# Performance work log

Hardware: AMD Instinct MI355X
Metric: run time of the kernel (lower is better)

## Reference

```python
"""Hybrid decoder trunk: DEPTH post-norm (DeepNorm) layers, each made of a parallel-branch
token-mixer sub-layer followed by a conv-gated MLP sub-layer.

Token-mixer sub-layer (all branches read the same residual stream x, which is the
output of the previous LayerNorm):
  one combined input projection x @ w_in whose columns are partitioned into
    MoBA q/k/v (8 heads x 64), dilated-attention q/k/v (12 heads x 64 in 3 dilation
    groups), short-conv B / C / h (512 channels) and 3 per-channel gate logits (3 x D).
  A: MoBA block-sparse causal attention (block 256, top-3 past blocks + own block, gathered).
  B: short gated causal depthwise conv  y = B * conv3(C * h).
  C: LongNet dilated sliding-window attention, groups (128,1), (512,4), (2048,16),
     group outputs combined per position with weights proportional to their softmax
     denominators (softmax over the groups' log-sum-exp).
  Each branch is projected to D_MODEL, merged with sigmoid gates, then one output projection.
Channel mixer: SwiGLU MLP with a causal depthwise width-3 conv after the up-projection.
Residual: x <- LayerNorm(alpha * x + sublayer(x)), alpha = (2*DEPTH)^(1/4).
No positional encoding (NoPE).

Input  x: (BATCH, SEQ, D_MODEL) float32.  Output: (BATCH, SEQ, D_MODEL).
"""
import jax, jax.numpy as jnp
from jax import lax
import numpy as np

D_MODEL = 1024
BATCH = 2
SEQ = 8192
DEPTH = 2

HEAD_DIM = 64
MOBA_HEADS = 8
MOBA_BLOCK = 256
MOBA_TOPK = 3
MOBA_QCHUNK = 128
MOBA_W = MOBA_HEADS * HEAD_DIM
DIL_GROUPS = ((128, 1), (512, 4), (2048, 16))
DIL_HEADS_PER_GROUP = 4
DIL_HEADS = DIL_HEADS_PER_GROUP * len(DIL_GROUPS)
DIL_W = DIL_HEADS * HEAD_DIM
DIL_OUT_W = DIL_HEADS_PER_GROUP * HEAD_DIM
CONV_WIDTH = 512
CONV_K = 3
N_BRANCH = 3
SPLIT_SIZES = (MOBA_W, MOBA_W, MOBA_W, DIL_W, DIL_W, DIL_W,
               CONV_WIDTH, CONV_WIDTH, CONV_WIDTH, N_BRANCH * D_MODEL)
IN_COLS = sum(SPLIT_SIZES)
D_FF = 2816
FFN_CONV_K = 3
DN_ALPHA = (2 * DEPTH) ** 0.25
DN_BETA = (8 * DEPTH) ** -0.25
LN_EPS = 1e-5


def layer_norm(x, g, b):
    xf = x.astype(jnp.float32)
    mu = jnp.mean(xf, axis=-1, keepdims=True)
    var = jnp.mean(jnp.square(xf - mu), axis=-1, keepdims=True)
    return ((xf - mu) * lax.rsqrt(var + LN_EPS)).astype(x.dtype) * g + b


def causal_dwconv(u, w):
    """Causal depthwise conv over positions. u: (B,S,C), w: (K,C); y_t = sum_j w_j u_{t-j}."""
    k = w.shape[0]
    s = u.shape[1]
    up = jnp.pad(u, ((0, 0), (k - 1, 0), (0, 0)))
    y = up[:, k - 1:k - 1 + s] * w[0]
    for j in range(1, k):
        y = y + up[:, k - 1 - j:k - 1 - j + s] * w[j]
    return y


def moba_attention(q, k, v):
    """MoBA causal attention. q,k,v: (B,S,H,Dh) -> (B,S,H*Dh)."""
    b, s, h, dh = q.shape
    nb = -(-s // MOBA_BLOCK)
    sp = nb * MOBA_BLOCK
    pad = ((0, 0), (0, sp - s), (0, 0), (0, 0))
    q, k, v = (jnp.pad(t, pad).transpose(0, 2, 1, 3) for t in (q, k, v))
    kb = k.reshape(b, h, nb, MOBA_BLOCK, dh)
    vb = v.reshape(b, h, nb, MOBA_BLOCK, dh)
    scale = HEAD_DIM ** -0.5
    kmean = jnp.mean(kb, axis=3)
    gate = jnp.einsum('bhsd,bhnd->bhsn', q, kmean).astype(jnp.float32)
    q_blk = jnp.arange(sp) // MOBA_BLOCK
    past = jnp.arange(nb)[None, :] < q_blk[:, None]
    gate = jnp.where(past, gate, -jnp.inf)
    n_sel = max(1, min(MOBA_TOPK, nb - 1))
    _, sel = lax.top_k(gate, n_sel)
    sel_valid = sel < q_blk[:, None]

    nc = sp // MOBA_QCHUNK
    qc_len = MOBA_QCHUNK

    def to_chunks(t):
        t = t.reshape(b, h, nc, qc_len, *t.shape[3:])
        return jnp.moveaxis(t, 2, 0)

    bi = jnp.arange(b)[:, None, None, None]
    hi = jnp.arange(h)[None, :, None, None]
    n_g = n_sel * MOBA_BLOCK

    def chunk_attn(args):
        qc, selc, validc, c = args
        q_pos = c * qc_len + jnp.arange(qc_len)
        blk = (c * qc_len) // MOBA_BLOCK
        kg = kb[bi, hi, selc]
        vg = vb[bi, hi, selc]
        ko = lax.dynamic_index_in_dim(kb, blk, axis=2, keepdims=False)
        vo = lax.dynamic_index_in_dim(vb, blk, axis=2, keepdims=False)
        s_sel = jnp.einsum('bhqd,bhqknd->bhqkn', qc, kg).astype(jnp.float32) * scale
        s_sel = jnp.where(validc[..., None], s_sel, -jnp.inf).reshape(b, h, qc_len, n_g)
        s_own = jnp.einsum('bhqd,bhnd->bhqn', qc, ko).astype(jnp.float32) * scale
        k_pos = blk * MOBA_BLOCK + jnp.arange(MOBA_BLOCK)
        s_own = jnp.where(k_pos[None, :] <= q_pos[:, None], s_own, -jnp.inf)
        p = jax.nn.softmax(jnp.concatenate([s_sel, s_own], axis=-1), axis=-1).astype(v.dtype)
        p_sel = p[..., :n_g].reshape(b, h, qc_len, n_sel, MOBA_BLOCK)
        return (jnp.einsum('bhqkn,bhqknd->bhqd', p_sel, vg)
                + jnp.einsum('bhqn,bhnd->bhqd', p[..., n_g:], vo))

    out = lax.map(chunk_attn, (to_chunks(q), to_chunks(sel), to_chunks(sel_valid),
                               jnp.arange(nc)))
    out = jnp.moveaxis(out, 0, 2).reshape(b, h, sp, dh)[:, :, :s]
    return out.transpose(0, 2, 1, 3).reshape(b, s, h * dh)


def dilated_group_attention(q, k, v, window, dilation):
    """Causal dilated sliding window: query t attends t - m*dilation, m = 0..window/dilation.
    q,k,v: (B,S,Hg,Dh) -> out (B,S,Hg,Dh), lse (B,S,Hg)."""
    b, s, h, dh = q.shape
    span = window // dilation
    blk = span
    l = s // dilation
    nb = -(-l // blk)
    lp = nb * blk
    scale = HEAD_DIM ** -0.5

    def split(t):
        t = t.reshape(b, l, dilation, h, dh).transpose(0, 2, 3, 1, 4)
        return jnp.pad(t, ((0, 0), (0, 0), (0, 0), (0, lp - l), (0, 0)))

    def band(t):
        tb = t.reshape(b, dilation, h, nb, blk, dh)
        prev = jnp.pad(tb, ((0, 0), (0, 0), (0, 0), (1, 0), (0, 0), (0, 0)))[:, :, :, :-1]
        return jnp.concatenate([prev, tb], axis=4)

    qs, ks, vs = split(q), split(k), split(v)
    qb = qs.reshape(b, dilation, h, nb, blk, dh)
    kb, vb = band(ks), band(vs)
    sc = jnp.einsum('brhnqd,brhnkd->brhnqk', qb, kb).astype(jnp.float32) * scale
    q_pos = jnp.arange(nb)[:, None, None] * blk + jnp.arange(blk)[None, :, None]
    k_pos = jnp.arange(nb)[:, None, None] * blk - blk + jnp.arange(2 * blk)[None, None, :]
    dist = q_pos - k_pos
    mask = (dist >= 0) & (dist <= span) & (k_pos >= 0)
    sc = jnp.where(mask, sc, -jnp.inf)
    lse = jax.nn.logsumexp(sc, axis=-1)
    p = jnp.exp(sc - lse[..., None]).astype(v.dtype)
    o = jnp.einsum('brhnqk,brhnkd->brhnqd', p, vb)

    def merge(t):
        t = t.reshape(b, dilation, h, lp, *t.shape[5:])[:, :, :, :l]
        t = jnp.moveaxis(t, 3, 1)
        return t.reshape(b, s, h, *t.shape[4:])

    return merge(o), merge(lse)


def dilated_mixture(q, k, v):
    """q,k,v: (B,S,DIL_HEADS,Dh) -> (B,S,DIL_OUT_W); groups combined by softmax denominators."""
    b, s = q.shape[:2]
    outs, lses = [], []
    for g, (window, dilation) in enumerate(DIL_GROUPS):
        hs = slice(g * DIL_HEADS_PER_GROUP, (g + 1) * DIL_HEADS_PER_GROUP)
        o, lse = dilated_group_attention(q[:, :, hs], k[:, :, hs], v[:, :, hs], window, dilation)
        outs.append(o)
        lses.append(lse)
    wts = jax.nn.softmax(jnp.stack(lses, axis=0), axis=0).astype(q.dtype)
    out = jnp.einsum('gbsh,gbshd->bshd', wts, jnp.stack(outs, axis=0))
    return out.reshape(b, s, DIL_OUT_W)


def mixer_sublayer(x, w_in, w_short_conv, w_moba_proj, w_dil_proj, w_conv_proj, w_mix_out):
    b, s, _ = x.shape
    split_points = tuple(int(i) for i in np.cumsum(SPLIT_SIZES)[:-1])
    qa, ka, va, qd, kd, vd, b_gate, c_gate, hc, gate_logits = jnp.split(
        x @ w_in, split_points, axis=-1)
    heads = lambda t, n: t.reshape(b, s, n, HEAD_DIM)
    y_moba = moba_attention(heads(qa, MOBA_HEADS), heads(ka, MOBA_HEADS), heads(va, MOBA_HEADS))
    y_conv = b_gate * causal_dwconv(c_gate * hc, w_short_conv)
    y_dil = dilated_mixture(heads(qd, DIL_HEADS), heads(kd, DIL_HEADS), heads(vd, DIL_HEADS))
    gates = jax.nn.sigmoid(gate_logits).reshape(b, s, N_BRANCH, D_MODEL)
    merged = (gates[:, :, 0] * (y_moba @ w_moba_proj)
              + gates[:, :, 1] * (y_conv @ w_conv_proj)
              + gates[:, :, 2] * (y_dil @ w_dil_proj))
    return merged @ w_mix_out


def conv_ffn_sublayer(x, w_up, w_ffn_conv, b_ffn_conv, w_down):
    u = causal_dwconv(x @ w_up, w_ffn_conv) + b_ffn_conv
    gate, val = jnp.split(u, 2, axis=-1)
    return (jax.nn.silu(gate) * val) @ w_down


def setup_inputs(seed: int = 0) -> dict:
    key = jax.random.key(seed)
    ks = jax.random.split(key, 16)
    nrm = lambda k, shape, sc: jax.random.normal(k, shape, jnp.float32) * sc
    L = DEPTH
    return {
        "x": nrm(ks[0], (BATCH, SEQ, D_MODEL), 1.0),
        "w_in": nrm(ks[1], (L, D_MODEL, IN_COLS), D_MODEL ** -0.5),
        "w_short_conv": nrm(ks[2], (L, CONV_K, CONV_WIDTH), CONV_K ** -0.5),
        "w_moba_proj": nrm(ks[3], (L, MOBA_W, D_MODEL), MOBA_W ** -0.5),
        "w_dil_proj": nrm(ks[4], (L, DIL_OUT_W, D_MODEL), DIL_OUT_W ** -0.5),
        "w_conv_proj": nrm(ks[5], (L, CONV_WIDTH, D_MODEL), CONV_WIDTH ** -0.5),
        "w_mix_out": nrm(ks[6], (L, D_MODEL, D_MODEL), DN_BETA * D_MODEL ** -0.5),
        "ln1_g": 1.0 + nrm(ks[7], (L, D_MODEL), 0.02),
        "ln1_b": nrm(ks[8], (L, D_MODEL), 0.02),
        "w_up": nrm(ks[9], (L, D_MODEL, 2 * D_FF), D_MODEL ** -0.5),
        "w_ffn_conv": nrm(ks[10], (L, FFN_CONV_K, 2 * D_FF), FFN_CONV_K ** -0.5),
        "b_ffn_conv": nrm(ks[11], (L, 2 * D_FF), 0.02),
        "w_down": nrm(ks[12], (L, D_FF, D_MODEL), DN_BETA * D_FF ** -0.5),
        "ln2_g": 1.0 + nrm(ks[13], (L, D_MODEL), 0.02),
        "ln2_b": nrm(ks[14], (L, D_MODEL), 0.02),
    }


def reference(x, w_in, w_short_conv, w_moba_proj, w_dil_proj, w_conv_proj, w_mix_out,
              ln1_g, ln1_b, w_up, w_ffn_conv, b_ffn_conv, w_down, ln2_g, ln2_b):
    for l in range(DEPTH):
        mix = mixer_sublayer(x, w_in[l], w_short_conv[l], w_moba_proj[l], w_dil_proj[l],
                             w_conv_proj[l], w_mix_out[l])
        x = layer_norm(DN_ALPHA * x + mix, ln1_g[l], ln1_b[l])
        ffn = conv_ffn_sublayer(x, w_up[l], w_ffn_conv[l], b_ffn_conv[l], w_down[l])
        x = layer_norm(DN_ALPHA * x + ffn, ln2_g[l], ln2_b[l])
    return x
```

## Files before the change

kernel.hip:

```cpp
#include <hip/hip_runtime.h>
#include <hip/hip_cooperative_groups.h>
#include <cstdio>
#include <cstdint>
namespace cg = cooperative_groups;

#define LAS __attribute__((address_space(3)))
#define GAS __attribute__((address_space(1)))
typedef unsigned short bf16_t;
typedef short bf16x8 __attribute__((ext_vector_type(8)));
typedef short s16x4 __attribute__((ext_vector_type(4)));
typedef float f32x4 __attribute__((ext_vector_type(4)));
typedef float f32x16 __attribute__((ext_vector_type(16)));
typedef unsigned u32x4 __attribute__((ext_vector_type(4)));
typedef unsigned u32x2 __attribute__((ext_vector_type(2)));
typedef float f32x2_t __attribute__((ext_vector_type(2)));
typedef __bf16 bf16x2_t __attribute__((ext_vector_type(2)));

constexpr int M_TOK = 16384, SEQ = 8192, DM = 1024, INC = 8448, DFF = 2816, DFF2 = 5632;
constexpr float LN_EPS = 1e-5f;
constexpr float DN_ALPHA = 1.41421356237f;
constexpr int NPH_LAYER = 11, NPH = 2 * NPH_LAYER;

constexpr size_t MiB = 1u << 20;
constexpr size_t W_IN = 1 * MiB;
// ... 195 lines not shown
                    const size_t off = (size_t)row * 1024 + u.c0 + bj * HALF + wc * 32 + 8 * fq;
                    const f32x4 b0 = *(const f32x4*)(base + off), b1 = *(const f32x4*)(base + off + 4);
                    *(f32x4*)(out + off) = b0 * DN_ALPHA + acc[ai][bj][m][0];
                    *(f32x4*)(out + off + 4) = b1 * DN_ALPHA + acc[ai][bj][m][1];
                }
            }
    }
};

struct SchedSimple {
    int nM, nN, G, c; const char* A; size_t a_tile; const char* B; size_t b_tile; unsigned ldb; bf16_t* O; int ldc;
    __device__ __forceinline__ bool next(int i, GUnit& u) const {
        const long L = (long)i * G + c; if (L >= (long)nM * nN) return false;
        int pm, pn; tile_order((int)L, nM, nN, pm, pn);
        u.A = A + (size_t)pm * a_tile; u.B = B + (size_t)pn * b_tile; u.ldb = ldb; u.O = O; u.ldc = ldc; u.r0 = pm * 256; u.c0 = pn * 256; return true;
    }
};
struct SchedIN {
    int G, c; const char* xb; const char* wt; unsigned char* ws;
    __device__ __forceinline__ bool next(int i, GUnit& u) const {
        const long L = (long)i * G + c; if (L >= 1344) return false;
        if (L < 1024) {
            int pm, pn; tile_order((int)L, 64, 16, pm, pn);
            const int wtile = pn < 4 ? pn : (pn < 10 ? pn + 2 : pn + 5);
            u.A = xb + (size_t)pm * 256 * 2048; u.B = wt + (size_t)wtile * 256 * 2048; u.ldb = 2048; u.r0 = pm * 256;
            size_t sec; int ct, ldc = 512;
            if (wtile < 2) { sec = B_QA; ct = wtile; }
            else if (wtile < 4) { sec = B_KA; ct = wtile - 2; }
            else if (wtile < 9) { sec = B_QD; ct = wtile - 6; ldc = 768; }
            else if (wtile < 12) { sec = B_KD; ct = wtile - 9; ldc = 768; }
            else if (wtile < 17) { sec = B_BC; ct = wtile - 15; }
            else if (wtile < 19) { sec = B_CC; ct = wtile - 17; }
            else { sec = B_HH; ct = wtile - 19; }
            u.O = (bf16_t*)(ws + sec); u.ldc = ldc; u.c0 = ct * 256;
        } else {
            const int v = (int)L - 1024, sub = v >> 6, it = v & 63;
            u.ldc = 16384; u.c0 = it * 256;
            if (sub < 2) {
                u.A = wt + (size_t)(1024 + 256 * sub) * 2048; u.B = xb + (size_t)it * 256 * 2048; u.ldb = 2048; u.O = (bf16_t*)(ws + B_VTA); u.r0 = 256 * sub;
            } else {
                const int g = sub - 2, r = 1 << (2 * g), b = it >> 5, idx = it & 31, per = 32 >> (2 * g), rho = idx / per, p0 = (idx % per) * 256;
                u.A = wt + (size_t)(3072 + 256 * g) * 2048; u.B = xb + (size_t)(b * SEQ + p0 * r + rho) * 2048; u.ldb = 2048u * (unsigned)r;
                u.O = (bf16_t*)(ws + B_VTD); u.r0 = 256 * g;
            }
        }
        return true;
    }
};

struct EpiFfn {
    const float* wf; const float* bfc; bf16_t* H; LAS float* bnd; bool dry;
    __device__ __forceinline__ void operator()(const f32x4 (&acc)[2][2][4][2], const GUnit& u, int wr, int wc, int fr, int fq) const {
        if (dry) return;
        const int lane = fq * 16 + fr;
        const int it = u.ldc;
        const int tmax = SEQ - 254 * it;
        const bool zero_halo = (it == 0) && (wr == 0);
        const int colloc = wc * 32 + 8 * fq;
        if (fr >= 14) {
#pragma unroll
            for (int ai = 0; ai < 2; ++ai)
#pragma unroll
                for (int bj = 0; bj < 2; ++bj)
#pragma unroll
                    for (int n = 0; n < 2; ++n)
                        *(LAS f32x4*)(bnd + ((ai * 2 + wr) * 2 + (fr - 14)) * 256 + bj * 128 + colloc + 4 * n) = acc[ai][bj][3][n];
        }
        asm volatile("s_waitcnt lgkmcnt(0)" ::: "memory");
        __builtin_amdgcn_s_barrier();
        asm volatile("" ::: "memory");
        const int src1 = (lane & 48) | ((fr + 15) & 15), src2 = (lane & 48) | ((fr + 14) & 15);
#pragma unroll
        for (int n = 0; n < 2; ++n) {
            const int gcol = u.c0 + colloc + 4 * n;
            f32x4 w[2][3], bb[2];
#pragma unroll
            for (int bj = 0; bj < 2; ++bj) {
#pragma unroll
                for (int j = 0; j < 3; ++j) w[bj][j] = *(const f32x4*)(wf + j * DFF2 + bj * DFF + gcol);
                bb[bj] = *(const f32x4*)(bfc + bj * DFF + gcol);
            }
#pragma unroll
            for (int ai = 0; ai < 2; ++ai) {
                const int gidx = ai * 2 + wr;
                f32x4 pr1[2], pr2[2];
#pragma unroll
                for (int bj = 0; bj < 2; ++bj) {
                    if (gidx > 0) {
                        pr1[bj] = *(const LAS f32x4*)(bnd + ((gidx - 1) * 2 + 1) * 256 + bj * 128 + colloc + 4 * n);
                        pr2[bj] = *(const LAS f32x4*)(bnd + ((gidx - 1) * 2 + (fr & 1)) * 256 + bj * 128 + colloc + 4 * n);
                    } else { pr1[bj] = (f32x4){0.f, 0.f, 0.f, 0.f}; pr2[bj] = (f32x4){0.f, 0.f, 0.f, 0.f}; }
                }
#pragma unroll
                for (int m = 0; m < 4; ++m) {
                    f32x4 o[2];
#pragma unroll
                    for (int bj = 0; bj < 2; ++bj) {
                        f32x4 cur = acc[ai][bj][m][n];
                        if (ai == 0 && m == 0) { if (zero_halo && fr < 2) cur = (f32x4){0.f, 0.f, 0.f, 0.f}; }
                        f32x4 c1, c2;
#pragma unroll
                        for (int e = 0; e < 4; ++e) { c1[e] = __shfl(cur[e], src1); c2[e] = __shfl(cur[e], src2); }
                        const f32x4 p1 = (fr >= 1) ? c1 : pr1[bj], p2 = (fr >= 2) ? c2 : pr2[bj];
                        o[bj] = w[bj][0] * cur + w[bj][1] * p1 + w[bj][2] * p2 + bb[bj];
                        pr1[bj] = c1; pr2[bj] = c2;
                    }
                    const int rl = ai * HALF + wr * 64 + m * 16 + fr;
                    if (rl >= 2 && (rl - 2) < tmax) {
                        float hv[4];
#pragma unroll
                        for (int e = 0; e < 4; ++e) hv[e] = o[0][e] * fast_sigmoid(o[0][e]) * o[1][e];
                        u32x2 pk; pk.x = cvtpk(hv[0], hv[1]); pk.y = cvtpk(hv[2], hv[3]);
                        *(u32x2*)(H + (size_t)(u.r0 + rl - 2) * DFF + gcol) = pk;
                    }
                }
            }
        }
    }
};
struct SchedFfn {
    int G, c; const char* xb; const char* wt;
    __device__ __forceinline__ bool next(int i, GUnit& u) const {
        const long L = (long)i * G + c; if (L >= 66 * 22) return false;
        int pm, pn; tile_order((int)L, 66, 22, pm, pn);
        const int b = pm / 33, it = pm % 33;
        u.A = xb + ((long)(b * SEQ + 254 * it) - 2) * 2048; u.B = wt + (size_t)pn * 256 * 2048; u.ldb = 2048; u.O = nullptr; u.ldc = it; u.r0 = b * SEQ + 254 * it; u.c0 = pn * 128;
        return true;
    }
};
}

__device__ __forceinline__ int crow(int r, int hi) { return (r & 3) + 8 * (r >> 2) + 4 * hi; }
struct AttnSt { f32x16 o0, o1; float m, l; };
struct Frags { bf16x8 k[4]; s16x4 v0[4]; s16x4 v1[4]; };

__device__ __forceinline__ void load_frags(Frags& f, const bf16_t* kp, const bf16_t* v0p, const bf16_t* v1p) {
#pragma unroll
    for (int d0 = 0; d0 < 4; ++d0) f.k[d0] = *(const bf16x8*)(kp + 16 * d0);
#pragma unroll
    for (int j = 0; j < 4; ++j) { f.v0[j] = *(const s16x4*)(v0p + 8 * j); f.v1[j] = *(const s16x4*)(v1p + 8 * j); }
}
#define CAT8(a, b) (bf16x8){a[0], a[1], a[2], a[3], b[0], b[1], b[2], b[3]}
__device__ __forceinline__ void attn_step(AttnSt& st, const bf16x8 (&qf)[4], const Frags& f, int kvbase, int hi, int lo_b, int hi_b) {
    f32x16 p;
#pragma unroll
    for (int r = 0; r < 16; ++r) p[r] = 0.f;
#pragma unroll
    for (int d0 = 0; d0 < 4; ++d0) p = __builtin_amdgcn_mfma_f32_32x32x16_bf16(f.k[d0], qf[d0], p, 0, 0, 0);
    const float C2 = 0.125f * 1.44269504089f;
    float mx = -INFINITY;
#pragma unroll
    for (int r = 0; r < 16; ++r) { const int kv = kvbase + crow(r, hi); float s = p[r] * C2; s = (kv >= lo_b && kv <= hi_b) ? s : -INFINITY; p[r] = s; mx = fmaxf(mx, s); }
    mx = fmaxf(mx, __shfl_xor(mx, 32));
    const float mn = fmaxf(st.m, mx);
    const float alpha = __builtin_amdgcn_exp2f(st.m - mn);
    float ps = 0.f;
#pragma unroll
    for (int r = 0; r < 16; ++r) { p[r] = __builtin_amdgcn_exp2f(p[r] - mn); ps += p[r]; }
    st.l = st.l * alpha + ps; st.m = mn;
#pragma unroll
    for (int r = 0; r < 16; ++r) { st.o0[r] *= alpha; st.o1[r] *= alpha; }
    u32x4 wa, wb;
    wa.x = cvtpk(p[0], p[1]); wa.y = cvtpk(p[2], p[3]); wa.z = cvtpk(p[4], p[5]); wa.w = cvtpk(p[6], p[7]);
    wb.x = cvtpk(p[8], p[9]); wb.y = cvtpk(p[10], p[11]); wb.z = cvtpk(p[12], p[13]); wb.w = cvtpk(p[14], p[15]);
    const bf16x8 pa = __builtin_bit_cast(bf16x8, wa), pb = __builtin_bit_cast(bf16x8, wb);
    st.o0 = __builtin_amdgcn_mfma_f32_32x32x16_bf16(CAT8(f.v0[0], f.v0[1]), pa, st.o0, 0, 0, 0);
    st.o0 = __builtin_amdgcn_mfma_f32_32x32x16_bf16(CAT8(f.v0[2], f.v0[3]), pb, st.o0, 0, 0, 0);
    st.o1 = __builtin_amdgcn_mfma_f32_32x32x16_bf16(CAT8(f.v1[0], f.v1[1]), pa, st.o1, 0, 0, 0);
    st.o1 = __builtin_amdgcn_mfma_f32_32x32x16_bf16(CAT8(f.v1[2], f.v1[3]), pb, st.o1, 0, 0, 0);
}
__device__ __forceinline__ void attn_init(AttnSt& st) {
#pragma unroll
    for (int r = 0; r < 16; ++r) { st.o0[r] = 0.f; st.o1[r] = 0.f; }
    st.m = -1e30f; st.l = 0.f;
}
__device__ __forceinline__ float attn_store(const AttnSt& st, bf16_t* orow, int hi, bool dry = false) {
    const float lt = st.l + __shfl_xor(st.l, 32);
    const float inv = 1.0f / lt;
    if (dry && lt > -1.0f) return lt;
#pragma unroll
    for (int g4 = 0; g4 < 4; ++g4) {
        u32x2 a, b;
        a.x = cvtpk(st.o0[4 * g4] * inv, st.o0[4 * g4 + 1] * inv); a.y = cvtpk(st.o0[4 * g4 + 2] * inv, st.o0[4 * g4 + 3] * inv);
        b.x = cvtpk(st.o1[4 * g4] * inv, st.o1[4 * g4 + 1] * inv); b.y = cvtpk(st.o1[4 * g4 + 2] * inv, st.o1[4 * g4 + 3] * inv);
        *(u32x2*)(orow + 8 * g4 + 4 * hi) = a;
        *(u32x2*)(orow + 32 + 8 * g4 + 4 * hi) = b;
    }
    return lt;
}

__device__ __forceinline__ void moba_tile(unsigned char* ws, int b, int h, int qblk, int w, int lane, bool dry = false) {
    const int l31 = lane & 31, hi = lane >> 5;
    const int q = qblk * 256 + w * 32 + l31;
    bf16_t* Qrow = (bf16_t*)(ws + B_QA) + (size_t)(b * SEQ + q) * 512 + h * 64;
    const bf16_t* Kl = (const bf16_t*)(ws + B_KA) + (size_t)(b * SEQ + l31) * 512 + h * 64 + 8 * hi;
    const bf16_t* V0 = (const bf16_t*)(ws + B_VTA) + (size_t)(h * 64 + l31) * 16384 + b * SEQ + 4 * hi;
    const bf16_t* V1 = V0 + (size_t)32 * 16384;
    unsigned mask = 0u;
    if (qblk > 0) {
        float qv[32];
#pragma unroll
        for (int c4 = 0; c4 < 4; ++c4) { const u32x4 t = *(const u32x4*)(Qrow + 32 * hi + 8 * c4);
            qv[8 * c4 + 0] = bflo(t.x); qv[8 * c4 + 1] = bfhi(t.x); qv[8 * c4 + 2] = bflo(t.y); qv[8 * c4 + 3] = bfhi(t.y);
            qv[8 * c4 + 4] = bflo(t.z); qv[8 * c4 + 5] = bfhi(t.z); qv[8 * c4 + 6] = bflo(t.w); qv[8 * c4 + 7] = bfhi(t.w); }
        const float* km = (const float*)(ws + WS_KMEAN) + (size_t)((b * 8 + h) * 32) * 64 + 32 * hi;
        float g[32];
#pragma unroll
        for (int j = 0; j < 32; ++j) {
            float s = 0.f;
            if (j < qblk) {
#pragma unroll
                for (int d4 = 0; d4 < 8; ++d4) { const f32x4 kk = *(const f32x4*)(km + j * 64 + 4 * d4);
                    s += qv[4 * d4] * kk[0] + qv[4 * d4 + 1] * kk[1] + qv[4 * d4 + 2] * kk[2] + qv[4 * d4 + 3] * kk[3]; }
            }
            g[j] = s + __shfl_xor(s, 32);
        }
#pragma unroll
        for (int pass = 0; pass < 3; ++pass) {
            float best = -INFINITY; int bi = -1;
#pragma unroll
            for (int j = 0; j < 32; ++j) { const bool ok = (j < qblk) && !((mask >> j) & 1u) && (g[j] > best); best = ok ? g[j] : best; bi = ok ? j : bi; }
            if (bi >= 0) mask |= 1u << bi;
        }
    }
    unsigned need = 0u;
    for (int j = 0; j < qblk; ++j) if (__any((int)((mask >> j) & 1u))) need |= 1u << j;
    need |= 1u << qblk;
    bf16x8 qf[4];
#pragma unroll
    for (int d0 = 0; d0 < 4; ++d0) qf[d0] = *(const bf16x8*)(Qrow + 16 * d0 + 8 * hi);
    AttnSt st; attn_init(st);
    int blk = __builtin_ctz(need); need &= need - 1u; int i = 0;
    Frags f, fn;
    { const int kv = blk * 256; load_frags(f, Kl + (size_t)kv * 512, V0 + kv, V1 + kv); }
    for (;;) {
        const int nst = (blk == qblk) ? (w + 1) : 8;
        int nblk = blk, ni = i + 1; bool has = true;
        if (ni >= nst) { if (need == 0u) has = false; else { nblk = __builtin_ctz(need); need &= need - 1u; ni = 0; } }
        if (has) { const int kv = nblk * 256 + ni * 32; load_frags(fn, Kl + (size_t)kv * 512, V0 + kv, V1 + kv); }
        const bool own = (blk == qblk);
        const bool sel = own || ((mask >> blk) & 1u);
        const int lo_b = sel ? -1 : 0x7fffffff, hi_b = own ? q : 0x7ffffff0;
        attn_step(st, qf, f, blk * 256 + i * 32, hi, lo_b, hi_b);
        if (!has) break;
        f = fn; blk = nblk; i = ni;
    }
    attn_store(st, Qrow, hi, dry);
}

template <bool DIAG>
__device__ __forceinline__ void attn_step2(AttnSt& st, const bf16x8 (&qf)[4], const Frags& f, int kvbase, int hi, bool sel, int q) {
    f32x16 p;
#pragma unroll
    for (int r = 0; r < 16; ++r) p[r] = 0.f;
#pragma unroll
    for (int d0 = 0; d0 < 4; ++d0) p = __builtin_amdgcn_mfma_f32_32x32x16_bf16(f.k[d0], qf[d0], p, 0, 0, 0);
    const float C2 = 0.125f * 1.44269504089f;
    float mx = -INFINITY;
#pragma unroll
    for (int r = 0; r < 16; ++r) { float s = p[r] * C2; if (DIAG) { const int kv = kvbase + crow(r, hi); s = (kv <= q) ? s : -INFINITY; } p[r] = s; mx = fmaxf(mx, s); }
    if (!DIAG) mx = sel ? mx : -INFINITY;
    mx = fmaxf(mx, __shfl_xor(mx, 32));
    const float mn = fmaxf(st.m, mx);
    const float alpha = __builtin_amdgcn_exp2f(st.m - mn);
    const float mne = (DIAG || sel) ? mn : INFINITY;
    float ps = 0.f;
#pragma unroll
    for (int r = 0; r < 16; ++r) { p[r] = __builtin_amdgcn_exp2f(p[r] - mne); ps += p[r]; }
    st.l = st.l * alpha + ps; st.m = mn;
#pragma unroll
    for (int r = 0; r < 16; ++r) { st.o0[r] *= alpha; st.o1[r] *= alpha; }
    u32x4 wa, wb;
    wa.x = cvtpk(p[0], p[1]); wa.y = cvtpk(p[2], p[3]); wa.z = cvtpk(p[4], p[5]); wa.w = cvtpk(p[6], p[7]);
    wb.x = cvtpk(p[8], p[9]); wb.y = cvtpk(p[10], p[11]); wb.z = cvtpk(p[12], p[13]); wb.w = cvtpk(p[14], p[15]);
    const bf16x8 pa = __builtin_bit_cast(bf16x8, wa), pb = __builtin_bit_cast(bf16x8, wb);
    st.o0 = __builtin_amdgcn_mfma_f32_32x32x16_bf16(CAT8(f.v0[0], f.v0[1]), pa, st.o0, 0, 0, 0);
    st.o0 = __builtin_amdgcn_mfma_f32_32x32x16_bf16(CAT8(f.v0[2], f.v0[3]), pb, st.o0, 0, 0, 0);
    st.o1 = __builtin_amdgcn_mfma_f32_32x32x16_bf16(CAT8(f.v1[0], f.v1[1]), pa, st.o1, 0, 0, 0);
    st.o1 = __builtin_amdgcn_mfma_f32_32x32x16_bf16(CAT8(f.v1[2], f.v1[3]), pb, st.o1, 0, 0, 0);
}
struct TileGen { unsigned rem; int blk, sub; bool valid; };
__device__ __forceinline__ void tg_init(TileGen& g, unsigned need) { g.blk = __builtin_ctz(need); g.rem = need & (need - 1u); g.sub = 0; g.valid = true; }
__device__ __forceinline__ void tg_next(TileGen& g) { if (++g.sub == 4) { g.sub = 0; if (g.rem == 0u) g.valid = false; else { g.blk = __builtin_ctz(g.rem); g.rem &= g.rem - 1u; } } }

__device__ __forceinline__ void moba_unit(unsigned char* ws, LAS unsigned char* lds, volatile LAS unsigned* MISC, int b, int h, int qblk, int w, int lane, int tid) {
    const int l31 = lane & 31, hi = lane >> 5;
    const int q = qblk * 256 + w * 32 + l31;
    bf16_t* Qrow = (bf16_t*)(ws + B_QA) + (size_t)(b * SEQ + q) * 512 + h * 64;
    unsigned mask = 0u;
    if (qblk > 0) {
        float qv[32];
#pragma unroll
        for (int c4 = 0; c4 < 4; ++c4) { const u32x4 t = *(const u32x4*)(Qrow + 32 * hi + 8 * c4);
            qv[8 * c4 + 0] = bflo(t.x); qv[8 * c4 + 1] = bfhi(t.x); qv[8 * c4 + 2] = bflo(t.y); qv[8 * c4 + 3] = bfhi(t.y);
            qv[8 * c4 + 4] = bflo(t.z); qv[8 * c4 + 5] = bfhi(t.z); qv[8 * c4 + 6] = bflo(t.w); qv[8 * c4 + 7] = bfhi(t.w); }
        const float* km = (const float*)(ws + WS_KMEAN) + (size_t)((b * 8 + h) * 32) * 64 + 32 * hi;
        float g[32];
#pragma unroll
        for (int j = 0; j < 32; ++j) {
            float s = 0.f;
            if (j < qblk) {
#pragma unroll
                for (int d4 = 0; d4 < 8; ++d4) { const f32x4 kk = *(const f32x4*)(km + j * 64 + 4 * d4);
                    s += qv[4 * d4] * kk[0] + qv[4 * d4 + 1] * kk[1] + qv[4 * d4 + 2] * kk[2] + qv[4 * d4 + 3] * kk[3]; }
            }
            g[j] = s + __shfl_xor(s, 32);
        }
#pragma unroll
        for (int pass = 0; pass < 3; ++pass) {
            float best = -INFINITY; int bi = -1;
#pragma unroll
            for (int j = 0; j < 32; ++j) { const bool ok = (j < qblk) && !((mask >> j) & 1u) && (g[j] > best); best = ok ? g[j] : best; bi = ok ? j : bi; }
            if (bi >= 0) mask |= 1u << bi;
        }
    }
    unsigned need_w = 0u;
    for (int j = 0; j < qblk; ++j) if (__any((int)((mask >> j) & 1u))) need_w |= 1u << j;
    if (lane == 0) MISC[16 + w] = need_w;
    bf16x8 qf[4];
#pragma unroll
    for (int d0 = 0; d0 < 4; ++d0) qf[d0] = *(const bf16x8*)(Qrow + 16 * d0 + 8 * hi);
    __syncthreads();
    unsigned need = 1u << qblk;
#pragma unroll
    for (int i = 0; i < 8; ++i) need |= MISC[16 + i];
    need = __builtin_amdgcn_readfirstlane(need);
    AttnSt st; attn_init(st);
    const int srow = tid >> 3, sc = tid & 7;
    const bf16_t* gK = (const bf16_t*)(ws + B_KA) + (size_t)(b * SEQ + srow) * 512 + h * 64 + 8 * sc;
    const bf16_t* gV = (const bf16_t*)(ws + B_VTA) + (size_t)(h * 64 + srow) * 16384 + b * SEQ + 8 * sc;
    const int woff = srow * 128 + ((sc ^ (srow & 7)) << 4);
#define MU_ISSUE(g, rk, rv) do { const int kv0_ = (g).blk * 256 + (g).sub * 64; rk = *(const u32x4*)(gK + (size_t)kv0_ * 512); rv = *(const u32x4*)(gV + kv0_); } while (0)
#define MU_WRITE(slot, rk, rv) do { *(LAS u32x4*)(lds + (slot) * 16384 + woff) = rk; *(LAS u32x4*)(lds + (slot) * 16384 + 8192 + woff) = rv; } while (0)
#define MU_COMPUTE(g, slot) do { const int blk_ = (g).blk; const bool own_ = (blk_ == qblk); \
        const bool sel_ = own_ || ((mask >> blk_) & 1u); const bool wn_ = own_ || ((need_w >> blk_) & 1u); \
        _Pragma("unroll") for (int i_ = 0; i_ < 2; ++i_) { const int si_ = (g).sub * 2 + i_; \
            if (wn_ && (!own_ || si_ <= w)) { Frags f_; const int kvr_ = 32 * i_ + l31; \
                _Pragma("unroll") for (int d0 = 0; d0 < 4; ++d0) f_.k[d0] = *(const LAS bf16x8*)(lds + (slot) * 16384 + kvr_ * 128 + (((2 * d0 + hi) ^ (kvr_ & 7)) << 4)); \
                _Pragma("unroll") for (int j_ = 0; j_ < 4; ++j_) { \
                    f_.v0[j_] = *(const LAS s16x4*)(lds + (slot) * 16384 + 8192 + l31 * 128 + (((4 * i_ + j_) ^ (l31 & 7)) << 4) + 8 * hi); \
                    f_.v1[j_] = *(const LAS s16x4*)(lds + (slot) * 16384 + 8192 + (l31 + 32) * 128 + (((4 * i_ + j_) ^ (l31 & 7)) << 4) + 8 * hi); } \
                if (own_ && si_ == w) attn_step2<true>(st, qf, f_, blk_ * 256 + si_ * 32, hi, true, q); \
                else attn_step2<false>(st, qf, f_, blk_ * 256 + si_ * 32, hi, sel_, q); } } } while (0)
    TileGen gi; tg_init(gi, need);
    TileGen gc = gi;
    u32x4 rk0, rv0, rk1, rv1;
    MU_ISSUE(gi, rk0, rv0); tg_next(gi);
    MU_ISSUE(gi, rk1, rv1); tg_next(gi);
    MU_WRITE(0, rk0, rv0);
    __syncthreads();
    for (;;) {
        if (gi.valid) { MU_ISSUE(gi, rk0, rv0); tg_next(gi); }
        MU_COMPUTE(gc, 0); tg_next(gc);
        if (!gc.valid) break;
        MU_WRITE(1, rk1, rv1);
        __syncthreads();
        if (gi.valid) { MU_ISSUE(gi, rk1, rv1); tg_next(gi); }
        MU_COMPUTE(gc, 1); tg_next(gc);
        if (!gc.valid) break;
        MU_WRITE(0, rk0, rv0);
        __syncthreads();
    }
#undef MU_ISSUE
#undef MU_WRITE
#undef MU_COMPUTE
    attn_store(st, Qrow, hi);
    __syncthreads();
}

__device__ __forceinline__ void dil_tile(unsigned char* ws, int tile, int lane, bool dry = false) {
    const int l31 = lane & 31, hi = lane >> 5;
    const int b = tile / 3072, rem = tile % 3072, hd = rem >> 8, t = rem & 255, g = hd >> 2, sh = 2 * g, r = 1 << sh;
    const int len = SEQ >> sh, tpr = len >> 5, rho = t / tpr, p0 = (t % tpr) * 32;
    const int p = p0 + l31, tok = p * r + rho;
    bf16_t* Qrow = (bf16_t*)(ws + B_QD) + (size_t)(b * SEQ + tok) * 768 + hd * 64;
    const bf16_t* Kl = (const bf16_t*)(ws + B_KD) + (size_t)(b * SEQ + rho) * 768 + hd * 64 + 8 * hi;
    const bf16_t* V0 = (const bf16_t*)(ws + B_VTD) + (size_t)(hd * 64 + l31) * 16384 + b * SEQ + rho * len + 4 * hi;
    const bf16_t* V1 = V0 + (size_t)32 * 16384;
    bf16x8 qf[4];
#pragma unroll
    for (int d0 = 0; d0 < 4; ++d0) qf[d0] = *(const bf16x8*)(Qrow + 16 * d0 + 8 * hi);
    AttnSt st; attn_init(st);
    int s = (p0 >= 128) ? 0 : ((128 - p0) >> 5);
    Frags f, fn;
    { const int kv = p0 - 128 + 32 * s; load_frags(f, Kl + (size_t)((kv + l31) * r) * 768, V0 + kv, V1 + kv); }
    for (;;) {
        const bool has = (s + 1) < 5;
        if (has) { const int kv = p0 - 128 + 32 * (s + 1); load_frags(fn, Kl + (size_t)((kv + l31) * r) * 768, V0 + kv, V1 + kv); }
        attn_step(st, qf, f, p0 - 128 + 32 * s, hi, p - 128, p);
        if (!has) break;
        f = fn; ++s;
    }
    const float lt = attn_store(st, Qrow, hi, dry);
    if (hi == 0 && !dry) ((float*)(ws + WS_LSE))[(size_t)(b * SEQ + tok) * 12 + hd] = 0.69314718056f * (st.m + __builtin_amdgcn_logf(lt));
}

__device__ __forceinline__ float wave_sum(float v) {
#pragma unroll
    for (int o = 1; o < 64; o <<= 1) v += __shfl_xor(v, o);
    return v;
}
template <bool PERM_UP = false>
__device__ __forceinline__ void transpose_item(const float* W, int K, int N, bf16_t* WT, LAS float* scr, int item, int lane) {
    const int nblk = N / 32, kb = item / nblk, nb = item % nblk, k0 = 64 * kb, n0 = 32 * nb;
#pragma unroll 8
    for (int i = 0; i < 32; ++i) { const int kk = 2 * i + (lane >> 5); scr[kk * 33 + (lane & 31)] = W[(size_t)(k0 + kk) * N + n0 + (lane & 31)]; }
    asm volatile("s_waitcnt lgkmcnt(0)" ::: "memory");
    const int c = lane & 7;
#pragma unroll
    for (int j = 0; j < 4; ++j) { const int n = (lane >> 3) + 8 * j; const LAS float* s = scr + (8 * c) * 33 + n;
        u32x4 o; o.x = cvtpk(s[0 * 33], s[1 * 33]); o.y = cvtpk(s[2 * 33], s[3 * 33]); o.z = cvtpk(s[4 * 33], s[5 * 33]); o.w = cvtpk(s[6 * 33], s[7 * 33]);
        int nr = n0 + n; if (PERM_UP) { const int hv = nr >= DFF ? 1 : 0, nn = nr - hv * DFF; nr = (nn >> 7) * 256 + hv * 128 + (nn & 127); }
        *(u32x4*)(WT + (size_t)nr * K + k0 + 8 * c) = o; }
    asm volatile("s_waitcnt lgkmcnt(0)" ::: "memory");
}

#define XB_TMO      128
#define XB_XCNT(j)  (256  + 64 * (j))
#define XB_XSUB(j)  (1280 + 64 * (j))
#define XB_XGEN(j)  (2304 + 64 * (j))
#define XB_TOP      3328
#define XB_TOPGEN   3392
#define XCD_BAR_WORDS 3456
#define XB_SPIN_CAP (1u << 22)
__device__ __forceinline__ unsigned xb_ld(unsigned* p)              { return __hip_atomic_load(p, __ATOMIC_RELAXED, __HIP_MEMORY_SCOPE_AGENT); }
__device__ __forceinline__ unsigned xb_add(unsigned* p, unsigned v) { return __hip_atomic_fetch_add(p, v, __ATOMIC_RELAXED, __HIP_MEMORY_SCOPE_AGENT); }
__device__ __forceinline__ unsigned xb_xcc_id() { return (unsigned)__builtin_amdgcn_s_getreg((3 << 11) | 20) & 0xFu; }
#define XB_SPIN(cond, bar) do { unsigned _sp = 0; while (cond) { __builtin_amdgcn_s_sleep(1); \
    if ((++_sp & 255u) == 0u) { if (xb_ld(&(bar)[XB_TMO])) break; if (_sp > XB_SPIN_CAP) { atomicAdd(&(bar)[XB_TMO], 1u); break; } } } } while (0)
struct XcdBarrier { unsigned* bar; unsigned x; volatile LAS unsigned* st; };
__device__ __forceinline__ XcdBarrier xcd_barrier_post(unsigned* bar, volatile LAS unsigned* st) {
    XcdBarrier b; b.bar = bar; b.x = xb_xcc_id(); b.st = st;
    if (threadIdx.x == 0) (void)xb_add(&bar[XB_XCNT(b.x)], 1u);
    return b;
}
__device__ __forceinline__ void xcd_barrier_complete(unsigned* bar, unsigned x, unsigned& nloc, unsigned& nx) {
    const unsigned G = gridDim.x * gridDim.y * gridDim.z;
    unsigned sum, cnt, mine, sp = 0u;
    for (;;) {
        sum = 0u; cnt = 0u; mine = 0u;
#pragma unroll
        for (unsigned j = 0; j < 16; ++j) { const unsigned c = xb_ld(&bar[XB_XCNT(j)]); sum += c; cnt += (c > 0u) ? 1u : 0u; mine = (j == x) ? c : mine; }
        if (sum == G) break;
        __builtin_amdgcn_s_sleep(1);
        if ((++sp & 255u) == 0u) { if (xb_ld(&bar[XB_TMO])) break; if (sp > XB_SPIN_CAP) { atomicAdd(&bar[XB_TMO], 1u); break; } }
    }
    nloc = mine > 0u ? mine : 1u; nx = cnt > 0u ? cnt : 1u;
}
__device__ __forceinline__ void xcd_barrier(const XcdBarrier& b) {
    asm volatile("s_waitcnt vmcnt(0)" ::: "memory");
    __syncthreads();
    if (threadIdx.x == 0) {
        unsigned* bar = b.bar;
        __builtin_amdgcn_s_waitcnt(0);
        unsigned nloc = b.st[0], nx = b.st[1];
        if (nloc == 0u) { xcd_barrier_complete(bar, b.x, nloc, nx); b.st[0] = nloc; b.st[1] = nx; }
        const unsigned old = xb_add(&bar[XB_XSUB(b.x)], 1u);
        const unsigned gen = old / nloc;
        if (old + 1u == (gen + 1u) * nloc) {
            __builtin_amdgcn_fence(__ATOMIC_RELEASE, "agent");
            asm volatile("s_waitcnt vmcnt(0)" ::: "memory");
            const unsigned og = xb_add(&bar[XB_TOP], 1u);
            const unsigned tg = og / nx;
            if (og + 1u == (tg + 1u) * nx) xb_add(&bar[XB_TOPGEN], 1u);
            else XB_SPIN(xb_ld(&bar[XB_TOPGEN]) == tg, bar);
            __builtin_amdgcn_fence(__ATOMIC_ACQUIRE, "agent");
            xb_add(&bar[XB_XGEN(b.x)], 1u);
            asm volatile("s_waitcnt vmcnt(0)" ::: "memory");
        } else {
            XB_SPIN(xb_ld(&bar[XB_XGEN(b.x)]) == gen, bar);
            __builtin_amdgcn_fence(__ATOMIC_ACQUIRE, "agent");
            asm volatile("s_waitcnt vmcnt(0)" ::: "memory");
        }
    }
    __syncthreads();
}

struct Params { const float* in[15]; float* out; unsigned char* ws; int ph_lo, ph_hi; };

__global__ void __launch_bounds__(512, 2) mega_fwd(Params P) {
    extern __shared__ __attribute__((aligned(16))) unsigned char lds_raw[];
    LAS unsigned char* lds = (LAS unsigned char*)lds_raw;
    cg::grid_group grid = cg::this_grid();
    volatile LAS unsigned* MISC = (volatile LAS unsigned*)(lds + 131072);
    if (threadIdx.x < 64) MISC[threadIdx.x] = 0u;
    __syncthreads();
    XcdBarrier xbar = xcd_barrier_post((unsigned*)((GAS unsigned char*)P.ws), MISC + 8);
#if defined(PROBE_GEMM) || defined(PROBE_EW)
    for (int it = 2 * P.ph_lo; it < 2 * P.ph_hi; ++it) {
        const int ph = it >> 1; int dflag = ((it & 1) == 0); asm volatile("" : "+s"(dflag));
#else
    for (int ph = P.ph_lo; ph < P.ph_hi; ++ph) {
        const int dflag = 0;
#endif
// ... 235 lines not shown
```

Before: 2.393 ms.

## Lazy softmax rescale, padded K/V LDS layout, and LDS-staged key means in MoBA

The online-softmax step now rescales the accumulators and running max only when some lane's new max exceeds the old one by more than 8 (log2 units), skipping most per-step rescale multiplies. The MoBA K/V LDS tiles switch from an XOR swizzle to padded row strides (144 and 136 bytes), and the V writes are split into two 8-byte stores. The per-block key means are staged into LDS once per workgroup, behind an added barrier, instead of being read from global memory by every lane. The unused moba_tile function is removed. The lazy rescale lets exponentials grow up to 2^8 before renormalising, which slightly changes the numerics, and the padded layout may bring different bank-conflict behaviour.

```diff
diff --git a/kernel.hip b/kernel.hip
--- a/kernel.hip
+++ b/kernel.hip
@@ -371,14 +371,17 @@
 #pragma unroll
     for (int r = 0; r < 16; ++r) { const int kv = kvbase + crow(r, hi); float s = p[r] * C2; s = (kv >= lo_b && kv <= hi_b) ? s : -INFINITY; p[r] = s; mx = fmaxf(mx, s); }
     mx = fmaxf(mx, __shfl_xor(mx, 32));
-    const float mn = fmaxf(st.m, mx);
-    const float alpha = __builtin_amdgcn_exp2f(st.m - mn);
+    if (__any(mx > st.m + 8.0f)) {
+        const float mn = fmaxf(st.m, mx);
+        const float alpha = __builtin_amdgcn_exp2f(st.m - mn);
+        st.l *= alpha; st.m = mn;
+#pragma unroll
+        for (int r = 0; r < 16; ++r) { st.o0[r] *= alpha; st.o1[r] *= alpha; }
+    }
     float ps = 0.f;
 #pragma unroll
-    for (int r = 0; r < 16; ++r) { p[r] = __builtin_amdgcn_exp2f(p[r] - mn); ps += p[r]; }
-    st.l = st.l * alpha + ps; st.m = mn;
-#pragma unroll
-    for (int r = 0; r < 16; ++r) { st.o0[r] *= alpha; st.o1[r] *= alpha; }
+    for (int r = 0; r < 16; ++r) { p[r] = __builtin_amdgcn_exp2f(p[r] - st.m); ps += p[r]; }
+    st.l += ps;
     u32x4 wa, wb;
     wa.x = cvtpk(p[0], p[1]); wa.y = cvtpk(p[2], p[3]); wa.z = cvtpk(p[4], p[5]); wa.w = cvtpk(p[6], p[7]);
     wb.x = cvtpk(p[8], p[9]); wb.y = cvtpk(p[10], p[11]); wb.z = cvtpk(p[12], p[13]); wb.w = cvtpk(p[14], p[15]);
@@ -408,65 +411,6 @@
     return lt;
 }
 
-__device__ __forceinline__ void moba_tile(unsigned char* ws, int b, int h, int qblk, int w, int lane, bool dry = false) {
-    const int l31 = lane & 31, hi = lane >> 5;
-    const int q = qblk * 256 + w * 32 + l31;
-    bf16_t* Qrow = (bf16_t*)(ws + B_QA) + (size_t)(b * SEQ + q) * 512 + h * 64;
-    const bf16_t* Kl = (const bf16_t*)(ws + B_KA) + (size_t)(b * SEQ + l31) * 512 + h * 64 + 8 * hi;
-    const bf16_t* V0 = (const bf16_t*)(ws + B_VTA) + (size_t)(h * 64 + l31) * 16384 + b * SEQ + 4 * hi;
-    const bf16_t* V1 = V0 + (size_t)32 * 16384;
-    unsigned mask = 0u;
-    if (qblk > 0) {
-        float qv[32];
-#pragma unroll
-        for (int c4 = 0; c4 < 4; ++c4) { const u32x4 t = *(const u32x4*)(Qrow + 32 * hi + 8 * c4);
-            qv[8 * c4 + 0] = bflo(t.x); qv[8 * c4 + 1] = bfhi(t.x); qv[8 * c4 + 2] = bflo(t.y); qv[8 * c4 + 3] = bfhi(t.y);
-            qv[8 * c4 + 4] = bflo(t.z); qv[8 * c4 + 5] = bfhi(t.z); qv[8 * c4 + 6] = bflo(t.w); qv[8 * c4 + 7] = bfhi(t.w); }
-        const float* km = (const float*)(ws + WS_KMEAN) + (size_t)((b * 8 + h) * 32) * 64 + 32 * hi;
-        float g[32];
-#pragma unroll
-        for (int j = 0; j < 32; ++j) {
-            float s = 0.f;
-            if (j < qblk) {
-#pragma unroll
-                for (int d4 = 0; d4 < 8; ++d4) { const f32x4 kk = *(const f32x4*)(km + j * 64 + 4 * d4);
-                    s += qv[4 * d4] * kk[0] + qv[4 * d4 + 1] * kk[1] + qv[4 * d4 + 2] * kk[2] + qv[4 * d4 + 3] * kk[3]; }
-            }
-            g[j] = s + __shfl_xor(s, 32);
-        }
-#pragma unroll
-        for (int pass = 0; pass < 3; ++pass) {
-            float best = -INFINITY; int bi = -1;
-#pragma unroll
-            for (int j = 0; j < 32; ++j) { const bool ok = (j < qblk) && !((mask >> j) & 1u) && (g[j] > best); best = ok ? g[j] : best; bi = ok ? j : bi; }
-            if (bi >= 0) mask |= 1u << bi;
-        }
-    }
-    unsigned need = 0u;
-    for (int j = 0; j < qblk; ++j) if (__any((int)((mask >> j) & 1u))) need |= 1u << j;
-    need |= 1u << qblk;
-    bf16x8 qf[4];
-#pragma unroll
-    for (int d0 = 0; d0 < 4; ++d0) qf[d0] = *(const bf16x8*)(Qrow + 16 * d0 + 8 * hi);
-    AttnSt st; attn_init(st);
-    int blk = __builtin_ctz(need); need &= need - 1u; int i = 0;
-    Frags f, fn;
-    { const int kv = blk * 256; load_frags(f, Kl + (size_t)kv * 512, V0 + kv, V1 + kv); }
-    for (;;) {
-        const int nst = (blk == qblk) ? (w + 1) : 8;
-        int nblk = blk, ni = i + 1; bool has = true;
-        if (ni >= nst) { if (need == 0u) has = false; else { nblk = __builtin_ctz(need); need &= need - 1u; ni = 0; } }
-        if (has) { const int kv = nblk * 256 + ni * 32; load_frags(fn, Kl + (size_t)kv * 512, V0 + kv, V1 + kv); }
-        const bool own = (blk == qblk);
-        const bool sel = own || ((mask >> blk) & 1u);
-        const int lo_b = sel ? -1 : 0x7fffffff, hi_b = own ? q : 0x7ffffff0;
-        attn_step(st, qf, f, blk * 256 + i * 32, hi, lo_b, hi_b);
-        if (!has) break;
-        f = fn; blk = nblk; i = ni;
-    }
-    attn_store(st, Qrow, hi, dry);
-}
-
 template <bool DIAG>
 __device__ __forceinline__ void attn_step2(AttnSt& st, const bf16x8 (&qf)[4], const Frags& f, int kvbase, int hi, bool sel, int q) {
     f32x16 p;
@@ -480,15 +424,18 @@
     for (int r = 0; r < 16; ++r) { float s = p[r] * C2; if (DIAG) { const int kv = kvbase + crow(r, hi); s = (kv <= q) ? s : -INFINITY; } p[r] = s; mx = fmaxf(mx, s); }
     if (!DIAG) mx = sel ? mx : -INFINITY;
     mx = fmaxf(mx, __shfl_xor(mx, 32));
-    const float mn = fmaxf(st.m, mx);
-    const float alpha = __builtin_amdgcn_exp2f(st.m - mn);
-    const float mne = (DIAG || sel) ? mn : INFINITY;
+    if (__any(mx > st.m + 8.0f)) {
+        const float mn = fmaxf(st.m, mx);
+        const float alpha = __builtin_amdgcn_exp2f(st.m - mn);
+        st.l *= alpha; st.m = mn;
+#pragma unroll
+        for (int r = 0; r < 16; ++r) { st.o0[r] *= alpha; st.o1[r] *= alpha; }
+    }
+    const float mne = (DIAG || sel) ? st.m : INFINITY;
     float ps = 0.f;
 #pragma unroll
     for (int r = 0; r < 16; ++r) { p[r] = __builtin_amdgcn_exp2f(p[r] - mne); ps += p[r]; }
-    st.l = st.l * alpha + ps; st.m = mn;
-#pragma unroll
-    for (int r = 0; r < 16; ++r) { st.o0[r] *= alpha; st.o1[r] *= alpha; }
+    st.l += ps;
     u32x4 wa, wb;
     wa.x = cvtpk(p[0], p[1]); wa.y = cvtpk(p[2], p[3]); wa.z = cvtpk(p[4], p[5]); wa.w = cvtpk(p[6], p[7]);
     wb.x = cvtpk(p[8], p[9]); wb.y = cvtpk(p[10], p[11]); wb.z = cvtpk(p[12], p[13]); wb.w = cvtpk(p[14], p[15]);
@@ -507,20 +454,23 @@
     const int q = qblk * 256 + w * 32 + l31;
     bf16_t* Qrow = (bf16_t*)(ws + B_QA) + (size_t)(b * SEQ + q) * 512 + h * 64;
     unsigned mask = 0u;
+    { const f32x4 kmv = *((const f32x4*)((const float*)(ws + WS_KMEAN) + (size_t)((b * 8 + h) * 32) * 64) + tid);
+      *((LAS f32x4*)(lds + 36864) + tid) = kmv; }
+    __syncthreads();
     if (qblk > 0) {
         float qv[32];
 #pragma unroll
         for (int c4 = 0; c4 < 4; ++c4) { const u32x4 t = *(const u32x4*)(Qrow + 32 * hi + 8 * c4);
             qv[8 * c4 + 0] = bflo(t.x); qv[8 * c4 + 1] = bfhi(t.x); qv[8 * c4 + 2] = bflo(t.y); qv[8 * c4 + 3] = bfhi(t.y);
             qv[8 * c4 + 4] = bflo(t.z); qv[8 * c4 + 5] = bfhi(t.z); qv[8 * c4 + 6] = bflo(t.w); qv[8 * c4 + 7] = bfhi(t.w); }
-        const float* km = (const float*)(ws + WS_KMEAN) + (size_t)((b * 8 + h) * 32) * 64 + 32 * hi;
+        const LAS float* km = (const LAS float*)(lds + 36864) + 32 * hi;
         float g[32];
 #pragma unroll
         for (int j = 0; j < 32; ++j) {
             float s = 0.f;
             if (j < qblk) {
 #pragma unroll
-                for (int d4 = 0; d4 < 8; ++d4) { const f32x4 kk = *(const f32x4*)(km + j * 64 + 4 * d4);
+                for (int d4 = 0; d4 < 8; ++d4) { const f32x4 kk = *(const LAS f32x4*)(km + j * 64 + 4 * d4);
                     s += qv[4 * d4] * kk[0] + qv[4 * d4 + 1] * kk[1] + qv[4 * d4 + 2] * kk[2] + qv[4 * d4 + 3] * kk[3]; }
             }
             g[j] = s + __shfl_xor(s, 32);
@@ -548,17 +498,17 @@
     const int srow = tid >> 3, sc = tid & 7;
     const bf16_t* gK = (const bf16_t*)(ws + B_KA) + (size_t)(b * SEQ + srow) * 512 + h * 64 + 8 * sc;
     const bf16_t* gV = (const bf16_t*)(ws + B_VTA) + (size_t)(h * 64 + srow) * 16384 + b * SEQ + 8 * sc;
-    const int woff = srow * 128 + ((sc ^ (srow & 7)) << 4);
+    const int woffK = srow * 144 + sc * 16, woffV = 9216 + srow * 136 + sc * 16;
 #define MU_ISSUE(g, rk, rv) do { const int kv0_ = (g).blk * 256 + (g).sub * 64; rk = *(const u32x4*)(gK + (size_t)kv0_ * 512); rv = *(const u32x4*)(gV + kv0_); } while (0)
-#define MU_WRITE(slot, rk, rv) do { *(LAS u32x4*)(lds + (slot) * 16384 + woff) = rk; *(LAS u32x4*)(lds + (slot) * 16384 + 8192 + woff) = rv; } while (0)
+#define MU_WRITE(slot, rk, rv) do { *(LAS u32x4*)(lds + (slot) * 17920 + woffK) = rk; *(LAS u32x2*)(lds + (slot) * 17920 + woffV) = (u32x2){rv.x, rv.y}; *(LAS u32x2*)(lds + (slot) * 17920 + woffV + 8) = (u32x2){rv.z, rv.w}; } while (0)
 #define MU_COMPUTE(g, slot) do { const int blk_ = (g).blk; const bool own_ = (blk_ == qblk); \
         const bool sel_ = own_ || ((mask >> blk_) & 1u); const bool wn_ = own_ || ((need_w >> blk_) & 1u); \
         _Pragma("unroll") for (int i_ = 0; i_ < 2; ++i_) { const int si_ = (g).sub * 2 + i_; \
             if (wn_ && (!own_ || si_ <= w)) { Frags f_; const int kvr_ = 32 * i_ + l31; \
-                _Pragma("unroll") for (int d0 = 0; d0 < 4; ++d0) f_.k[d0] = *(const LAS bf16x8*)(lds + (slot) * 16384 + kvr_ * 128 + (((2 * d0 + hi) ^ (kvr_ & 7)) << 4)); \
+                _Pragma("unroll") for (int d0 = 0; d0 < 4; ++d0) f_.k[d0] = *(const LAS bf16x8*)(lds + (slot) * 17920 + kvr_ * 144 + ((2 * d0 + hi) << 4)); \
                 _Pragma("unroll") for (int j_ = 0; j_ < 4; ++j_) { \
-                    f_.v0[j_] = *(const LAS s16x4*)(lds + (slot) * 16384 + 8192 + l31 * 128 + (((4 * i_ + j_) ^ (l31 & 7)) << 4) + 8 * hi); \
-                    f_.v1[j_] = *(const LAS s16x4*)(lds + (slot) * 16384 + 8192 + (l31 + 32) * 128 + (((4 * i_ + j_) ^ (l31 & 7)) << 4) + 8 * hi); } \
+                    f_.v0[j_] = *(const LAS s16x4*)(lds + (slot) * 17920 + 9216 + l31 * 136 + ((4 * i_ + j_) << 4) + 8 * hi); \
+                    f_.v1[j_] = *(const LAS s16x4*)(lds + (slot) * 17920 + 9216 + (l31 + 32) * 136 + ((4 * i_ + j_) << 4) + 8 * hi); } \
                 if (own_ && si_ == w) attn_step2<true>(st, qf, f_, blk_ * 256 + si_ * 32, hi, true, q); \
                 else attn_step2<false>(st, qf, f_, blk_ * 256 + si_ * 32, hi, sel_, q); } } } while (0)
     TileGen gi; tg_init(gi, need);
```

After: 2.318 ms. 1.03x faster.
